# Kernel optimization log

Hardware: AMD Instinct MI355X
Metric: run time of the kernel (lower is better)

The kernel has to match this reference:

```python
"""One inference step of a 1-layer hybrid decoder (Hymba-style parallel head groups).

Each layer does the following.
- h = RMSNorm(x). One combined input projection h @ w_in of shape (D_MODEL, 4096) produces the
  HGRN2 group [q | f | i | g] (4 x 512) and the retention group [q | k | v | g] (4 x 512).
- HGRN2 group (4 heads, expand dim 128). f = lb + (1-lb)*sigmoid(W_f h) and k = 1 - f.
  The state update is S_t = diag(f_t) S_{t-1} + k_t i_t^T and the readout is o_t = S_t^T q_t.
  The readout then gets a per-head RMSNorm and a swish output gate.
- Retention group (4 heads, qk dim 128, v dim 128). Rotary positions are applied to q and k.
  Each head has a fixed decay gamma_h = 1 - 2^(-5-h), giving S_t = gamma S_{t-1} + k_t v_t^T
  and o_t = S_t^T q_t. The readout gets a per-head group norm and a swish gate.
- The two groups are concatenated (1024 wide) and passed through one output projection w_out;
  the result is added to the residual.
- h = RMSNorm(x), then up = h @ w_ffn_in of shape (2*D_FF). A causal depthwise conv of width 3
  over positions is applied to up, then u, g = split and the block output is
  (silu(g) * u) @ w_ffn_out, added to the residual.
- A final RMSNorm is applied after the last layer.
Both recurrences are computed chunkwise; within a chunk the decay is exact per token, so every
token reads exactly the state after itself (per-token causal).

Inputs:
  x_prompt (BATCH, SEQ, D_MODEL), positions 0..SEQ-1, starting from zero state.
  x_sample (DEC_BATCH, DEC_SEQ, D_MODEL), positions PAST_LEN..PAST_LEN+DEC_SEQ-1.
  state_hgrn (DEPTH, DEC_BATCH, H_A, DK_A, DV_A)
  state_ret  (DEPTH, DEC_BATCH, H_B, DK_B, DV_B)
  state_conv (DEPTH, DEC_BATCH, CONV_W-1, 2*D_FF): last 2 up-projected rows.
Returns (y_prompt, y_sample, new_hgrn_prompt, new_ret_prompt, new_conv_prompt,
         new_hgrn_sample, new_ret_sample, new_conv_sample):
  y_prompt (BATCH, SEQ, D_MODEL), y_sample (DEC_BATCH, DEC_SEQ, D_MODEL)
  new_hgrn_* (DEPTH, B, H_A, DK_A, DV_A), new_ret_* (DEPTH, B, H_B, DK_B, DV_B),
  new_conv_* (DEPTH, B, CONV_W-1, 2*D_FF), with B = BATCH or DEC_BATCH.
"""
import jax, jax.numpy as jnp
from jax import lax

D_MODEL = 1024
BATCH = 8
SEQ = 2048
DEPTH = 1
DEC_BATCH = 128
DEC_SEQ = 8
PAST_LEN = 16384

MIX_WIDTH = D_MODEL
A_WIDTH = MIX_WIDTH // 2
B_WIDTH = MIX_WIDTH - A_WIDTH
H_A = 4
DK_A = A_WIDTH // H_A
DV_A = A_WIDTH // H_A
H_B = 4
DK_B = B_WIDTH // H_B
DV_B = B_WIDTH // H_B
IN_WIDTH = 4 * A_WIDTH + 4 * B_WIDTH
D_FF = 2816
CONV_W = 3
CHUNK = 64
ROPE_BASE = 10000.0
EPS = 1e-6


F32 = jnp.float32


def _rmsnorm(x, w):
    xf = x.astype(F32)
    return xf * lax.rsqrt(jnp.mean(xf * xf, axis=-1, keepdims=True) + EPS) * w.astype(F32)


def _groupnorm(x, w):
    xf = x.astype(F32)
    mu = jnp.mean(xf, axis=-1, keepdims=True)
    xc = xf - mu
    return xc * lax.rsqrt(jnp.mean(xc * xc, axis=-1, keepdims=True) + EPS) * w.astype(F32)


def _heads(a, h):
    return a.reshape(a.shape[0], a.shape[1], h, -1)


def _rope(x, pos):
    half = x.shape[-1] // 2
    inv = 1.0 / (ROPE_BASE ** (jnp.arange(half, dtype=F32) / half))
    ang = pos.astype(F32)[:, None] * inv[None, :]
    cos = jnp.cos(ang)[None, :, None, :]
    sin = jnp.sin(ang)[None, :, None, :]
    x1, x2 = x[..., :half], x[..., half:]
    return jnp.concatenate([x1 * cos - x2 * sin, x1 * sin + x2 * cos], axis=-1)


def _chunk_len(t):
    return CHUNK if t % CHUNK == 0 else t


def _to_chunks(a, c):
    nb, nt, h, d = a.shape
    return a.reshape(nb, nt // c, c, h, d).transpose(1, 0, 3, 2, 4)


def _from_chunks(a):
    n, nb, h, c, d = a.shape
    return a.transpose(1, 0, 3, 2, 4).reshape(nb, n * c, h, d)


def _hgrn2_chunked(q, k, log_f, v, s0):
    """S_t = diag(f_t) S_{t-1} + k_t v_t^T, o_t = S_t^T q_t. q,k,log_f (B,T,H,DK); v (B,T,H,DV)."""
    c = _chunk_len(q.shape[1])
    mask = jnp.tril(jnp.ones((c, c), dtype=bool))[:, :, None]

    def step(S, inp):
        qq, kk, gg, vv = inp
        b = jnp.cumsum(gg, axis=2)
        rel = b[:, :, :, None, :] - b[:, :, None, :, :]
        dec = jnp.where(mask, jnp.exp(jnp.where(mask, rel, 0.0)), 0.0)
        scores = jnp.einsum('bhtd,bhsd,bhtsd->bhts', qq, kk, dec)
        o = (jnp.einsum('bhts,bhsv->bhtv', scores, vv)
             + jnp.einsum('bhtd,bhdv->bhtv', qq * jnp.exp(b), S))
        b_last = b[:, :, -1:, :]
        S_new = (jnp.exp(b_last[:, :, 0, :])[..., None] * S
                 + jnp.einsum('bhsd,bhsv->bhdv', kk * jnp.exp(b_last - b), vv))
        return S_new, o

    S, o = lax.scan(step, s0, (_to_chunks(q, c), _to_chunks(k, c), _to_chunks(log_f, c), _to_chunks(v, c)))
    return _from_chunks(o), S


def _retention_chunked(q, k, v, s0, log_gamma):
    """S_t = gamma S_{t-1} + k_t v_t^T, o_t = S_t^T q_t, per-head scalar gamma."""
    c = _chunk_len(q.shape[1])
    idx = jnp.arange(c, dtype=F32)
    rel = idx[:, None] - idx[None, :]
    causal = rel >= 0
    lg = log_gamma[:, None, None]
    dec = jnp.where(causal[None], jnp.exp(jnp.where(causal, rel, 0.0)[None] * lg), 0.0)
    inner = jnp.exp((idx + 1.0)[None, :] * log_gamma[:, None])[..., None]
    sdec = jnp.exp((c - 1.0 - idx)[None, :] * log_gamma[:, None])[..., None]
    cdec = jnp.exp(c * log_gamma)[:, None, None]

    def step(S, inp):
        qq, kk, vv = inp
        scores = jnp.einsum('bhtd,bhsd->bhts', qq, kk) * dec
        o = jnp.einsum('bhts,bhsv->bhtv', scores, vv) + jnp.einsum('bhtd,bhdv->bhtv', qq, S) * inner
        S_new = cdec * S + jnp.einsum('bhsd,bhsv->bhdv', kk * sdec, vv)
        return S_new, o

    S, o = lax.scan(step, s0, (_to_chunks(q, c), _to_chunks(k, c), _to_chunks(v, c)))
    return _from_chunks(o), S


def _token_mix(h, pos, s_a, s_b, w_in, lb, norm_a, norm_b, w_out):
    nb, nt, _ = h.shape
    proj = h @ w_in
    A, Bw = A_WIDTH, B_WIDTH
    qa, fa, ia, ga, qb, kb, vb, gb = jnp.split(
        proj, [A, 2 * A, 3 * A, 4 * A, 4 * A + Bw, 4 * A + 2 * Bw, 4 * A + 3 * Bw], axis=-1)
    lbh = lb.reshape(H_A, DK_A)
    f = lbh + (1.0 - lbh) * jax.nn.sigmoid(_heads(fa.astype(F32), H_A))
    oa, s_a_new = _hgrn2_chunked(_heads(qa.astype(F32), H_A), 1.0 - f, jnp.log(f),
                                 _heads(ia.astype(F32), H_A), s_a.astype(F32))
    oa = _rmsnorm(oa, norm_a) * jax.nn.silu(_heads(ga.astype(F32), H_A))
    log_gamma = jnp.log1p(-jnp.exp2(-5.0 - jnp.arange(H_B, dtype=F32)))
    qr = _rope(_heads(qb.astype(F32), H_B), pos)
    kr = _rope(_heads(kb.astype(F32), H_B), pos) * (DK_B ** -0.5)
    ob, s_b_new = _retention_chunked(qr, kr, _heads(vb.astype(F32), H_B), s_b.astype(F32), log_gamma)
    ob = _groupnorm(ob, norm_b) * jax.nn.silu(_heads(gb.astype(F32), H_B))
    o = jnp.concatenate([oa.reshape(nb, nt, A), ob.reshape(nb, nt, Bw)], axis=-1).astype(h.dtype)
    return o @ w_out, s_a_new, s_b_new


def _conv_ffn(h, buf, w_up, conv_w, conv_b, w_down):
    nt = h.shape[1]
    up = h @ w_up
    ext = jnp.concatenate([buf.astype(up.dtype), up], axis=1)
    c = conv_b + sum(ext[:, j:j + nt] * conv_w[j] for j in range(CONV_W))
    u, g = jnp.split(c, 2, axis=-1)
    return (jax.nn.silu(g) * u) @ w_down, ext[:, nt:]


def _trunk(x, pos, s_a, s_b, s_c, w_norm1, w_in, hgrn_lb, hgrn_norm_w, ret_norm_w, w_out,
           w_norm2, w_ffn_in, conv_w, conv_b, w_ffn_out, w_norm_f):
    lb_all = jnp.cumsum(jax.nn.softmax(hgrn_lb.astype(F32), axis=0), axis=0)
    na, nbs, nc = [], [], []
    for l in range(DEPTH):
        h = _rmsnorm(x, w_norm1[l]).astype(x.dtype)
        mix, sa, sb = _token_mix(h, pos, s_a[l], s_b[l], w_in[l], lb_all[l], hgrn_norm_w[l],
                                 ret_norm_w[l], w_out[l])
        x = x + mix
        h = _rmsnorm(x, w_norm2[l]).astype(x.dtype)
        ff, sc = _conv_ffn(h, s_c[l], w_ffn_in[l], conv_w[l], conv_b[l], w_ffn_out[l])
        x = x + ff
        na.append(sa); nbs.append(sb); nc.append(sc)
    y = _rmsnorm(x, w_norm_f).astype(x.dtype)
    return (y, jnp.stack(na).astype(x.dtype), jnp.stack(nbs).astype(x.dtype),
            jnp.stack(nc).astype(x.dtype))


def setup_inputs(seed: int = 0) -> dict:
    key = jax.random.key(seed)
    ks = jax.random.split(key, 20)
    nrm = jax.random.normal
    return {
        "x_prompt": nrm(ks[0], (BATCH, SEQ, D_MODEL), F32),
        "x_sample": nrm(ks[1], (DEC_BATCH, DEC_SEQ, D_MODEL), F32),
        "state_hgrn": 0.3 * nrm(ks[2], (DEPTH, DEC_BATCH, H_A, DK_A, DV_A), F32),
        "state_ret": 0.3 * nrm(ks[3], (DEPTH, DEC_BATCH, H_B, DK_B, DV_B), F32),
        "state_conv": nrm(ks[4], (DEPTH, DEC_BATCH, CONV_W - 1, 2 * D_FF), F32),
        "w_norm1": 1.0 + 0.02 * nrm(ks[5], (DEPTH, D_MODEL), F32),
        "w_in": nrm(ks[6], (DEPTH, D_MODEL, IN_WIDTH), F32) * D_MODEL ** -0.5,
        "hgrn_lb": 0.1 * nrm(ks[7], (DEPTH + 1, A_WIDTH), F32),
        "hgrn_norm_w": 1.0 + 0.02 * nrm(ks[8], (DEPTH, DV_A), F32),
        "ret_norm_w": 1.0 + 0.02 * nrm(ks[9], (DEPTH, DV_B), F32),
        "w_out": nrm(ks[10], (DEPTH, MIX_WIDTH, D_MODEL), F32) * MIX_WIDTH ** -0.5,
        "w_norm2": 1.0 + 0.02 * nrm(ks[11], (DEPTH, D_MODEL), F32),
        "w_ffn_in": nrm(ks[12], (DEPTH, D_MODEL, 2 * D_FF), F32) * D_MODEL ** -0.5,
        "conv_w": nrm(ks[13], (DEPTH, CONV_W, 2 * D_FF), F32) * CONV_W ** -0.5,
        "conv_b": 0.02 * nrm(ks[14], (DEPTH, 2 * D_FF), F32),
        "w_ffn_out": nrm(ks[15], (DEPTH, D_FF, D_MODEL), F32) * D_FF ** -0.5,
        "w_norm_f": 1.0 + 0.02 * nrm(ks[16], (D_MODEL,), F32),
    }


def reference(x_prompt, x_sample, state_hgrn, state_ret, state_conv, w_norm1, w_in, hgrn_lb,
              hgrn_norm_w, ret_norm_w, w_out, w_norm2, w_ffn_in, conv_w, conv_b, w_ffn_out,
              w_norm_f):
    nbp, ntp, _ = x_prompt.shape
    nts = x_sample.shape[1]
    pos_p = jnp.arange(ntp, dtype=jnp.int32)
    pos_s = PAST_LEN + jnp.arange(nts, dtype=jnp.int32)
    z_a = jnp.zeros((DEPTH, nbp, H_A, DK_A, DV_A), F32)
    z_b = jnp.zeros((DEPTH, nbp, H_B, DK_B, DV_B), F32)
    z_c = jnp.zeros((DEPTH, nbp, CONV_W - 1, 2 * D_FF), x_prompt.dtype)
    y_prompt, ha_p, rb_p, cv_p = _trunk(
        x_prompt, pos_p, z_a, z_b, z_c, w_norm1, w_in, hgrn_lb, hgrn_norm_w, ret_norm_w, w_out,
        w_norm2, w_ffn_in, conv_w, conv_b, w_ffn_out, w_norm_f)
    y_sample, ha_s, rb_s, cv_s = _trunk(
        x_sample, pos_s, state_hgrn, state_ret, state_conv, w_norm1, w_in, hgrn_lb, hgrn_norm_w,
        ret_norm_w, w_out, w_norm2, w_ffn_in, conv_w, conv_b, w_ffn_out, w_norm_f)
    return (y_prompt, y_sample, ha_p, rb_p, cv_p, ha_s, rb_s, cv_s)
```

## Files before the change

### kernel.hip

```cpp
#include <hip/hip_runtime.h>
#include <cstdio>
#include <cstdint>
namespace pg8 {
#define PG8_LAS __attribute__((address_space(3)))
typedef unsigned short bf16_t;
typedef short bf16x8 __attribute__((ext_vector_type(8)));
typedef float f32x4 __attribute__((ext_vector_type(4)));
typedef unsigned u32x4 __attribute__((ext_vector_type(4)));
typedef unsigned u32x2 __attribute__((ext_vector_type(2)));
constexpr int BM = 256, BK = 64, HALF = 128, HTB = HALF * BK * 2  , STAGE_BYTES = 8 * HTB, NXCD = 8, WGM = 8;

__host__ __device__ __forceinline__ int lds_byte(int r, int c) { const int st = (r >> 4) * 2 + (c >> 5), rr = r & 15, cc = c & 31, ob = rr * 64 + cc * 2; return st * 1024 + (ob ^ (((ob >> 9) & 1) << 5)); }
__host__ __device__ __forceinline__ void stage_rc(int b, int& R, int& C) { const int st = b / 1024, sb = b % 1024, swz = sb ^ (((sb >> 9) & 1) << 5); R = (st >> 1) * 16 + swz / 64; C = (st & 1) * 32 + (swz % 64) / 2; }
__host__ __device__ __forceinline__ int perm32(int rho) { const int n = rho >> 4, i = rho & 15; return 8 * (i >> 2) + 4 * n + (i & 3); }

struct Unit { int pm, pn; };
struct Gemm { const bf16_t* A; const bf16_t* Bt; int M, N, K; };

struct StaticOrder {
    int nM, nN, nwg, G, c;
    __host__ __device__ void init(int M, int N, int G_, int c_) { nM = M / BM; nN = N / BM; nwg = nM * nN; G = G_; c = c_; }
    __host__ __device__ bool next(int i, Unit& u) const {
        const long L = (long)i * G + c; if (L >= nwg) return false;
        int wgid = (int)L; { const int q = nwg / NXCD, r = nwg % NXCD, xcd = wgid % NXCD, off = wgid / NXCD; wgid = (xcd < r ? xcd * (q + 1) : r * (q + 1) + (xcd - r) * q) + off; }
        const int nig = WGM * nN, gid = wgid / nig, fm = gid * WGM, gsz = (nM - fm) < WGM ? (nM - fm) : WGM;
        u.pm = fm + ((wgid % nig) % gsz); u.pn = (wgid % nig) / gsz; return true;
    }
    __device__ __forceinline__ void a_ready(const Unit&) const {}
    __device__ __forceinline__ void done(const Unit&) const {}
};
typedef __bf16 bf16x2_t __attribute__((ext_vector_type(2)));
typedef float f32x2_t __attribute__((ext_vector_type(2)));
__device__ __forceinline__ unsigned cvt_pk_bf16(float lo, float hi) { const f32x2_t v = {lo, hi}; return __builtin_bit_cast(unsigned, __builtin_convertvector(v, bf16x2_t)); }
constexpr float RMS_EPS = 1e-6f;
struct EpiScaleBf16 {
    static constexpr bool PERM = true, AFTER_DRAIN = false;
    bf16_t* O; int ldc; const float* ss;
    __device__ __forceinline__ void operator()(const f32x4 (&acc)[2][2][4][2], const Unit& u, int wr, int wc, int fr, int fq) const {
        const int row0 = u.pm * BM + wr * 64 + fr, col0 = u.pn * BM + wc * 32 + 8 * fq;
#pragma unroll
        for (int ai = 0; ai < 2; ++ai)
#pragma unroll
// ... 9 lines not shown
    static constexpr bool PERM = false, AFTER_DRAIN = false;
    const float* Xp; const float* Xs; float* out; bf16_t* xb; float* ss;
    __device__ __forceinline__ void operator()(const f32x4 (&acc)[2][2][4][2], const Unit& u, int wr, int wc, int fr, int fq) const {
        const int row0 = u.pm * BM + wr * 64 + fr, col0 = u.pn * BM + wc * 32 + 4 * fq;
        const float* X = u.pm < 64 ? Xp : Xs - (size_t)16384 * 1024;
#pragma unroll
        for (int ai = 0; ai < 2; ++ai)
#pragma unroll
            for (int m = 0; m < 4; ++m) { const int row = row0 + ai * HALF + m * 16; const size_t off = (size_t)row * 1024 + col0; float sq = 0.f;
#pragma unroll
                for (int bj = 0; bj < 2; ++bj)
#pragma unroll
                    for (int n = 0; n < 2; ++n) { const f32x4 x = *(const f32x4*)(X + off + bj * HALF + n * 16) + acc[ai][bj][m][n];
                        *(f32x4*)(out + off + bj * HALF + n * 16) = x; sq += (x[0] * x[0] + x[1] * x[1]) + (x[2] * x[2] + x[3] * x[3]);
                        if (xb) { u32x2 w; w.x = cvt_pk_bf16(x[0], x[1]); w.y = cvt_pk_bf16(x[2], x[3]); *(u32x2*)(xb + off + bj * HALF + n * 16) = w; } }
                sq += __shfl_xor(sq, 16); sq += __shfl_xor(sq, 32);
                if (fq == 0) atomicAdd(ss + row, sq); }
    }
};

__device__ __forceinline__ float fexp2(float x) { return __builtin_amdgcn_exp2f(x); }
__device__ __forceinline__ float flog2(float x) { return __builtin_amdgcn_logf(x); }
__device__ __forceinline__ float frcp(float x) { return __builtin_amdgcn_rcpf(x); }
__device__ __forceinline__ float fsigmoid(float x) { return frcp(1.0f + fexp2(-1.4426950408889634f * x)); }
struct EpiPrep {
    static constexpr bool PERM = true, AFTER_DRAIN = false;
    bf16_t* RB; const float* ss; const float* LB; const float* ROPE; float* DVP; float* DVS;
    __device__ __forceinline__ void operator()(const f32x4 (&acc)[2][2][4][2], const Unit& u, int wr, int wc, int fr, int fq) const {
        asm volatile("" : "+v"(fr), "+v"(fq));
        const int kind = u.pn & 1, hp = u.pn >> 1;
        const int row0 = u.pm * BM + wr * 64 + fr, cp = wc * 32 + 8 * fq;
        const bool smp = u.pm >= 64;
// ... 122 lines not shown
                        if (m == 3 && fr >= 14) { float* rp = RAW + (size_t)(blk * 4 + fr - 12) * 5632 + u.pn * 256 + cp + 4 * n; *(f32x4*)rp = U; *(f32x4*)(rp + 128) = G;
                            if ((blk & 31) == 31) { float* cp_ = cvp + (size_t)((blk >> 5) * 2 + (fr - 14)) * 5632 + ch0; *(f32x4*)cp_ = U; *(f32x4*)(cp_ + 2816) = G; } }
                    }
                    const f32x4 cu = bu + wu[0] * u2 + wu[1] * u1 + wu[2] * U, cg = bg + wg[0] * g2 + wg[1] * g1 + wg[2] * G;
                    f32x4 a;
#pragma unroll
                    for (int e = 0; e < 4; ++e) a[e] = cg[e] * fsigmoid(cg[e]) * cu[e];
                    u32x2 w; w.x = cvt_pk_bf16(a[0], a[1]); w.y = cvt_pk_bf16(a[2], a[3]);
                    if (smp || m > 0 || fr >= 2) *(u32x2*)(ACT + (size_t)row * 2816 + ch0) = w;
                    Up = U; Gp = G;
                }
            }
        }
    }
};
template <class Epi, class Sched, bool ALIGN_EPI = false, bool SP2 = false, bool ABLK = false>
__device__ __forceinline__ void gemm_phase(PG8_LAS unsigned char* lds, const Gemm g, const Sched& S, const Epi& E) {
    int tid = threadIdx.x; asm volatile("" : "+v"(tid));
    const int wid = __builtin_amdgcn_readfirstlane(tid >> 6), lane = tid & 63, wr = wid >> 2, wc = wid & 3, fr = lane & 15, fq = lane >> 4;
    const int K = g.K, nt = K / BK;
    unsigned voffA[2], voffB[2];
#pragma unroll
    for (int i = 0; i < 2; ++i) { int R, C; stage_rc(tid * 16 + i * 8192, R, C); const int Rb = Epi::PERM ? ((R & ~31) + perm32(R & 31)) : R;
        voffA[i] = ABLK ? (unsigned)(((R >> 4) * (K >> 3) + (C >> 3)) * 256 + (R & 15) * 16) : (unsigned)(R * K + C) * 2u; voffB[i] = (unsigned)(Rb * K + C) * 2u; }
    const size_t kstep = (size_t)(BK * 2), kstepA = ABLK ? (size_t)(BK / 8) * 256 : kstep;
    const size_t hstep = (size_t)HALF * K * 2;
    const size_t tstep = 2 * hstep;
    const unsigned ldsw = (unsigned)wid * 1024u;
    const int aoff = lds_byte(wr * 64 + fr, fq * 8), boff = lds_byte(wc * 32 + fr, fq * 8);
#define PG8_SA(b, h) (((b) * 2 + (h)) * HTB)
#define PG8_SB(b, h) ((4 + (b) * 2 + (h)) * HTB)
#define PG8_STAGE(bufoff, gbase, voff) do { _Pragma("unroll") for (int _i = 0; _i < 2; ++_i) \
        __builtin_amdgcn_global_load_lds((const unsigned*)((const char*)(gbase) + (voff)[_i]), (PG8_LAS unsigned*)(lds + (bufoff) + ldsw + _i * 8192), 16, 0, 0); } while (0)
#define PG8_LDA(dst, b, h) do { _Pragma("unroll") for (int m = 0; m < 4; ++m) _Pragma("unroll") for (int k = 0; k < 2; ++k) dst[m][k] = *(const PG8_LAS bf16x8*)(lds + PG8_SA(b, h) + aoff + m * 2048 + k * 1024); } while (0)
#define PG8_LDB(dst, b, h) do { _Pragma("unroll") for (int n = 0; n < 2; ++n) _Pragma("unroll") for (int k = 0; k < 2; ++k) dst[n][k] = *(const PG8_LAS bf16x8*)(lds + PG8_SB(b, h) + boff + n * 2048 + k * 1024); } while (0)
#define PG8_MMA(ai, bj, At, Bt) do { __builtin_amdgcn_s_setprio(1); _Pragma("unroll") for (int m = 0; m < 4; ++m) _Pragma("unroll") for (int n = 0; n < 2; ++n) _Pragma("unroll") for (int k = 0; k < 2; ++k) \
        acc[ai][bj][m][n] = __builtin_amdgcn_mfma_f32_16x16x32_bf16(Bt[n][k], At[m][k], acc[ai][bj][m][n], 0, 0, 0); __builtin_amdgcn_s_setprio(0); } while (0)
#define PG8_WAIT_V(n) asm volatile("s_waitcnt vmcnt(" #n ")" ::: "memory")
#define PG8_WAIT_L(n) asm volatile("s_waitcnt lgkmcnt(" #n ")" ::: "memory")
#define PG8_BAR __builtin_amdgcn_s_barrier()
#define PG8_SCHED __builtin_amdgcn_sched_barrier(0)
    Unit cur, nxt; int ui = 0;
    if (!S.next(0, cur)) return;
    f32x4 acc[2][2][4][2];
#pragma unroll
    for (int a = 0; a < 2; ++a)
#pragma unroll
        for (int b = 0; b < 2; ++b)
#pragma unroll
            for (int m = 0; m < 4; ++m)
#pragma unroll
                for (int n = 0; n < 2; ++n) acc[a][b][m][n] = (f32x4){0.f, 0.f, 0.f, 0.f};
    bf16x8 At[4][2], B0[2][2], B1[2][2];
    const char* cA = (const char*)g.A + (size_t)cur.pm * tstep; const char* cB = (const char*)g.Bt + (size_t)cur.pn * tstep;
    S.a_ready(cur);
    if constexpr (SP2) {
        PG8_STAGE(PG8_SB(0, 0), cB, voffB); PG8_STAGE(PG8_SB(0, 1), cB + hstep, voffB); PG8_STAGE(PG8_SA(0, 0), cA, voffA); PG8_STAGE(PG8_SA(0, 1), cA + hstep, voffA);
        if (wr == 1) PG8_BAR;
        PG8_WAIT_V(2); PG8_BAR;
        PG8_STAGE(PG8_SB(1, 0), cB + kstep, voffB); PG8_STAGE(PG8_SA(1, 0), cA + kstepA, voffA); PG8_STAGE(PG8_SB(1, 1), cB + hstep + kstep, voffB);
        PG8_WAIT_V(6); PG8_BAR;
    } else {
        PG8_STAGE(PG8_SB(0, 0), cB, voffB); PG8_STAGE(PG8_SA(0, 0), cA, voffA); PG8_STAGE(PG8_SB(0, 1), cB + hstep, voffB); PG8_STAGE(PG8_SA(0, 1), cA + hstep, voffA);
        if (wr == 1) PG8_BAR;
        PG8_WAIT_V(4); PG8_BAR;
        PG8_STAGE(PG8_SB(1, 0), cB + kstep, voffB); PG8_STAGE(PG8_SA(1, 0), cA + kstepA, voffA); PG8_STAGE(PG8_SB(1, 1), cB + hstep + kstep, voffB);
        PG8_WAIT_V(6); PG8_BAR;
    }
    for (;;) {
        const bool has_next = S.next(ui + 1, nxt);
        const char* nA = has_next ? (const char*)g.A + (size_t)nxt.pm * tstep : cA; const char* nB = has_next ? (const char*)g.Bt + (size_t)nxt.pn * tstep : cB;
        for (int t = 0; t < nt; t += 2) {
            const bool last = (t == nt - 2);
            const char* a1 = cA + (size_t)(t + 1) * kstepA;
            const char* a2 = last ? nA : cA + (size_t)(t + 2) * kstepA; const char* b2 = last ? nB : cB + (size_t)(t + 2) * kstep;
            const char* a3 = a2 + kstepA; const char* b3 = b2 + kstep;
            if (last && has_next) S.a_ready(nxt);
            if constexpr (SP2) {
            PG8_LDB(B0, 0, 0); PG8_LDB(B1, 0, 1); PG8_SCHED; PG8_LDA(At, 0, 0); PG8_STAGE(PG8_SA(1, 1), a1 + hstep, voffA);
            PG8_WAIT_V(8); PG8_WAIT_L(0); PG8_BAR; PG8_MMA(0, 0, At, B0); PG8_MMA(0, 1, At, B1); PG8_BAR; PG8_SCHED;
            PG8_LDA(At, 0, 1); PG8_STAGE(PG8_SB(0, 0), b2, voffB); PG8_STAGE(PG8_SB(0, 1), b2 + hstep, voffB); PG8_STAGE(PG8_SA(0, 0), a2, voffA);
            PG8_WAIT_V(8); PG8_WAIT_L(0); PG8_BAR; PG8_MMA(1, 0, At, B0); PG8_MMA(1, 1, At, B1); PG8_BAR; PG8_SCHED;
            PG8_LDB(B0, 1, 0); PG8_LDB(B1, 1, 1); PG8_SCHED; PG8_LDA(At, 1, 0); PG8_STAGE(PG8_SA(0, 1), a2 + hstep, voffA);
            PG8_WAIT_V(8); PG8_WAIT_L(0); PG8_BAR; PG8_MMA(0, 0, At, B0); PG8_MMA(0, 1, At, B1); PG8_BAR; PG8_SCHED;
            PG8_LDA(At, 1, 1); PG8_STAGE(PG8_SB(1, 0), b3, voffB); PG8_STAGE(PG8_SB(1, 1), b3 + hstep, voffB); PG8_STAGE(PG8_SA(1, 0), a3, voffA);
            PG8_WAIT_V(8); PG8_WAIT_L(0); PG8_BAR; PG8_MMA(1, 0, At, B0); PG8_MMA(1, 1, At, B1); PG8_BAR; PG8_SCHED;
// ... 51 lines not shown
constexpr int TP = 2048, NBP = 8, TS = 8, NBS = 128, PAST = 16384;
constexpr int INW = 4096, DFF = 2816, UPW = 5632, HD = 128, NH = 4;
constexpr size_t MiB = 1u << 20, KiB = 1024;
constexpr size_t WS_CTL = 0, CTL_ZERO_BYTES = 320 * KiB;
constexpr size_t WS_SS2 = 64 * KiB, WS_SS3 = 192 * KiB;
constexpr size_t WS_WIN = 1 * MiB, WS_WOUT = 9 * MiB, WS_WUP = 11 * MiB, WS_WDN = 22 * MiB;
constexpr size_t WS_ROPE = 28 * MiB;
constexpr size_t WS_SS1 = 30 * MiB;
constexpr size_t WS_LB = 30 * MiB + 96 * KiB;
constexpr size_t WS_DVP = 30 * MiB + 128 * KiB;
constexpr size_t WS_DVS = 30 * MiB + 640 * KiB;
constexpr size_t WS_XB = 32 * MiB;
constexpr size_t WS_PROJ = 66 * MiB;
constexpr size_t WS_OHAT = 202 * MiB;
constexpr size_t WS_RAW = 66 * MiB, WS_ACT = 160 * MiB;
constexpr size_t WS_END = 256 * MiB;
static_assert(WS_WDN + (size_t)D * DFF * 2 <= WS_ROPE && WS_ROPE + 2056 * 64 * 8 <= WS_SS1 && WS_SS1 + M * 4 <= WS_XB && WS_XB + (size_t)M * D * 2 <= WS_PROJ, "ws map 1");
static_assert(WS_PROJ + (size_t)M * INW * 2 <= WS_OHAT && WS_OHAT + (size_t)M * D * 2 <= WS_END && WS_RAW + (size_t)(M / 64) * 4 * UPW * 4 <= WS_ACT && WS_ACT + (size_t)M * DFF * 2 <= WS_END, "ws map 2");
constexpr int CW_TMO = 0, CW_CODE = 1, CW_BAR = 4096;
constexpr int RING_OFF = 0, RING_BYTES = 131072;
constexpr int LDSCTL_OFF = RING_BYTES, MISC_OFF = LDSCTL_OFF + 320;
constexpr int LDS_BYTES = 163840;
constexpr int RQK_OFF = 0, RV_OFF = 98304, RP_OFF = MISC_OFF + 128, RP_STRIDE = 144, RP_BYTES = 64 * RP_STRIDE, RSTAT_OFF = RP_OFF + 2 * RP_BYTES, RSTAT_BYTES = 4096, RDVEC_OFF = RSTAT_OFF + 2 * RSTAT_BYTES, R_END = RDVEC_OFF + 1536;
static_assert(RP_OFF % 16 == 0 && R_END <= LDS_BYTES, "LDS map");
#define GAS __attribute__((address_space(1)))
#define LAS __attribute__((address_space(3)))
typedef unsigned short bf16;
typedef unsigned v4u __attribute__((ext_vector_type(4)));
typedef unsigned v2u __attribute__((ext_vector_type(2)));
typedef float f32x4 __attribute__((ext_vector_type(4)));
typedef GAS unsigned gu32;
#define RLX_AGENT __ATOMIC_RELAXED, __HIP_MEMORY_SCOPE_AGENT
#define LDS_WAIT() asm volatile("s_waitcnt lgkmcnt(0)" ::: "memory")
#define VM_WAIT() asm volatile("s_waitcnt vmcnt(0)" ::: "memory")
// ... 293 lines not shown
    RBAR();
#undef ABL_ON
#undef REC_ROW0
#undef REC_UB
#undef REC_HEAD
#undef REC_LOADQK
#undef REC_STOREQK
#undef REC_LOADV
#undef REC_STOREV
#undef REC_LOADG
#undef REC_LOADS
#undef REC_PTILE
#undef REC_PHASE1
}

struct Args { const float* in[17]; float* out; unsigned char* ws; };
__global__ void __launch_bounds__(NWAVES * 64, 2) hyb_fwd(Args args) {
    extern __shared__ __attribute__((aligned(16))) unsigned char lds_raw[];
    LAS unsigned char* lds = (LAS unsigned char*)lds_raw;
    volatile LAS unsigned* MISC = (volatile LAS unsigned*)(lds + MISC_OFF);
    const int tid = threadIdx.x, lane = tid & 63, wave = __builtin_amdgcn_readfirstlane(tid >> 6);
    const int G = gridDim.x; const int bx = blockIdx.x; const int vcu = (G % 8 == 0) ? (bx % 8) * (G / 8) + bx / 8 : bx;
    unsigned char* ws = args.ws;
    gu32* ctl = (gu32*)(ws + WS_CTL);
    const float* x_prompt = args.in[0]; const float* x_sample = args.in[1]; const float* state_hgrn = args.in[2]; const float* state_ret = args.in[3]; const float* state_conv = args.in[4];
    const float* w_norm1 = args.in[5]; const float* w_in = args.in[6]; const float* hgrn_lb = args.in[7]; const float* hgrn_norm_w = args.in[8]; const float* ret_norm_w = args.in[9];
    const float* w_out = args.in[10]; const float* w_norm2 = args.in[11]; const float* w_ffn_in = args.in[12]; const float* conv_w = args.in[13]; const float* conv_b = args.in[14];
    const float* w_ffn_out = args.in[15]; const float* w_norm_f = args.in[16];
    float* out_y = args.out;
    float* out_hgp = out_y + (size_t)M * D; float* out_rtp = out_hgp + (size_t)NBP * NH * HD * HD; float* out_cvp = out_rtp + (size_t)NBP * NH * HD * HD;
    float* out_hgs = out_cvp + (size_t)NBP * 2 * UPW; float* out_rts = out_hgs + (size_t)NBS * NH * HD * HD; float* out_cvs = out_rts + (size_t)NBS * NH * HD * HD;
    bf16* WIN = (bf16*)(ws + WS_WIN); bf16* WOUT = (bf16*)(ws + WS_WOUT); bf16* WUP = (bf16*)(ws + WS_WUP); bf16* WDN = (bf16*)(ws + WS_WDN);
    float2* ROPE = (float2*)(ws + WS_ROPE); float* LBT = (float*)(ws + WS_LB); float* DVP = (float*)(ws + WS_DVP); float* DVS = (float*)(ws + WS_DVS); float* SS1 = (float*)(ws + WS_SS1); float* SS2 = (float*)(ws + WS_SS2); float* SS3 = (float*)(ws + WS_SS3);
    bf16* XB = (bf16*)(ws + WS_XB); bf16* PROJ = (bf16*)(ws + WS_PROJ); bf16* OHAT = (bf16*)(ws + WS_OHAT); float* RAW = (float*)(ws + WS_RAW); bf16* ACT = (bf16*)(ws + WS_ACT);

    for (int u = tid; u < (LDS_BYTES - LDSCTL_OFF) / 4; u += NWAVES * 64) ((LAS unsigned*)(lds + LDSCTL_OFF))[u] = 0u;
    __syncthreads();
    XcdBarrier bar = xcd_barrier_post((unsigned*)(ctl + CW_BAR), MISC + 8);
    const int gw = vcu * NWAVES + wave, NGW = G * NWAVES;

#if PH_MASK & 1
    _Pragma("unroll") for (int rep_ = 0; rep_ < REPS(0); ++rep_) {
    {
        LAS float* scr = (LAS float*)(lds + RING_OFF + wave * 16384);
        constexpr int I_IN = (D / 64) * (INW / 32), I_OUT = (D / 64) * (D / 32), I_UP = (D / 64) * (UPW / 32), I_DN = (DFF / 64) * (D / 32);
        constexpr int NITEMS = I_IN + I_OUT + I_UP + I_DN;
        for (int it = gw; it < NITEMS; it += NGW) {
            int r = it;
            if (r < I_IN) { p0_transpose_item<2>(w_in, D, INW, WIN, w_norm1, scr, r, lane); continue; } r -= I_IN;
            if (r < I_OUT) { p0_transpose_item<0>(w_out, D, D, WOUT, nullptr, scr, r, lane); continue; } r -= I_OUT;
            if (r < I_UP) { p0_transpose_item<1>(w_ffn_in, D, UPW, WUP, w_norm2, scr, r, lane); continue; } r -= I_UP;
            p0_transpose_item<0>(w_ffn_out, DFF, D, WDN, nullptr, scr, r, lane);
        }
        for (int m = gw; m < M; m += NGW) x_row_to_bf16(m < MP ? x_prompt + (size_t)m * D : x_sample + (size_t)(m - MP) * D, XB + (size_t)m * D, SS1 + m, lane);
        if (bx == 0) { const float a0 = hgrn_lb[tid], a1 = hgrn_lb[512 + tid]; const float mx = fmaxf(a0, a1), e0 = expf(a0 - mx), e1 = expf(a1 - mx); LBT[tid] = e0 / (e0 + e1); }
        for (int i = vcu * 512 + tid; i < 2056 * 64; i += G * 512) {
            const int p = i >> 6, j = i & 63; const int pos = p < 2048 ? p : PAST + (p - 2048);
            const double inv = exp2(-(double)j * (13.287712379549449 / 64.0));
            float c, s; sincos_acc((double)pos * inv, c, s); ROPE[i] = make_float2(c, s);
        }
    }
    xcd_barrier(bar);

    }
#endif
#if PH_MASK & 2
    _Pragma("unroll") for (int rep_ = 0; rep_ < REPS(1); ++rep_) {
    {
        pg8::Gemm g{XB, WIN, M, INW, D}; pg8::StaticOrder S; S.init(M, INW, G, bx);
        pg8::EpiPrep E{PROJ, SS1, LBT, (const float*)ROPE, DVP, DVS};
        pg8::gemm_phase<pg8::EpiPrep, pg8::StaticOrder, true, true>(lds + RING_OFF, g, S, E);
    }
    xcd_barrier(bar);

    }
#endif
#if PH_MASK & 4
    _Pragma("unroll") for (int rep_ = 0; rep_ < REPS(2); ++rep_) {
    {
        if (bx < 64) { if (rep_ == 0) {
            const int b = (bx >> 2) & 7, h = bx & 3;
            if (bx < 32) rec_core<false, false>(lds, PROJ, DVP, hgrn_norm_w, nullptr, out_hgp + (size_t)(b * 4 + h) * HD * HD, OHAT, (bf16*)SS1, h, b, 0, 32);
            else rec_core<true, false>(lds, PROJ, DVP, ret_norm_w, nullptr, out_rtp + (size_t)(b * 4 + h) * HD * HD, OHAT, (bf16*)SS1, h, b, 0, 32);
        } else if (REP_SEL & 1) {
            const int b = (bx >> 2) & 7, h = bx & 3; float* sdum = (float*)(ws + 236 * MiB) + (size_t)bx * HD * HD;
            if (bx < 32) rec_core<false, false, REP_ABL>(lds, PROJ, DVP, hgrn_norm_w, nullptr, sdum, XB, (bf16*)SS1, h, b, 0, 32);
            else rec_core<true, false, REP_ABL>(lds, PROJ, DVP, ret_norm_w, nullptr, sdum, XB, (bf16*)SS1, h, b, 0, 32);
        } } else if (rep_ == 0 || (REP_SEL & 2)) {
            const int idx = bx - 64, nw_ = G - 64;
            const int cnt = idx < 512 ? (512 - idx + nw_ - 1) / nw_ : 0;
            if (cnt > 0) { rec_core<false, true>(lds, PROJ, DVS, hgrn_norm_w, state_hgrn, out_hgs, OHAT, (bf16*)SS1, 0, idx, nw_, cnt);
                           rec_core<true, true>(lds, PROJ, DVS, ret_norm_w, state_ret, out_rts, OHAT, (bf16*)SS1, 0, idx, nw_, cnt); }
        }
    }
    xcd_barrier(bar);

    }
#endif
#if PH_MASK & 8
    {
        pg8::Gemm g{OHAT, WOUT, M, D, D}; pg8::StaticOrder S; S.init(M, D, G, bx);
        pg8::EpiResF32 E{x_prompt, x_sample, out_y, XB, SS2};
        pg8::gemm_phase<pg8::EpiResF32, pg8::StaticOrder, true, true, true>(lds + RING_OFF, g, S, E);
    }
    xcd_barrier(bar);

#endif
#if PH_MASK & 16
    _Pragma("unroll") for (int rep_ = 0; rep_ < REPS(4); ++rep_) {
    {
        pg8::Gemm g{XB, WUP, M, UPW, D}; pg8::StaticOrder S; S.init(M, UPW, G, bx);
        pg8::EpiConvAct E{ACT, SS2, conv_w, conv_b, state_conv, RAW, out_cvp, out_cvs};
        pg8::gemm_phase<pg8::EpiConvAct, pg8::StaticOrder, true, true>(lds + RING_OFF, g, S, E);
    }
    xcd_barrier(bar);
    }

#endif
#if PH_MASK & 32
    {
        pg8::Gemm g{ACT, WDN, M, D, DFF}; pg8::StaticOrder S; S.init(M, D, G, bx);
        {
            pg8::Unit u0; const bool has = S.next(0, u0);
            if (has && u0.pm < 64) {
                for (int it = tid; it < 8 * 704; it += NWAVES * 64) {
                    const int cgp = it % 704, kj = it / 704, k = kj >> 1, j = kj & 1, blk = u0.pm * 4 + k;
                    const int tile = cgp >> 5, c4 = (cgp & 31) * 4, pcol = tile * 256 + c4, ch = tile * 128 + c4;
                    const bool first = (blk & 31) == 0;
                    const float* cur = RAW + (size_t)(blk * 4 + j) * UPW + pcol;
                    const float* p1 = first ? cur : (j == 0 ? RAW + (size_t)((blk - 1) * 4 + 3) * UPW + pcol : RAW + (size_t)(blk * 4) * UPW + pcol);
                    const float* p2 = first ? cur : (j == 0 ? RAW + (size_t)((blk - 1) * 4 + 2) * UPW + pcol : RAW + (size_t)((blk - 1) * 4 + 3) * UPW + pcol);
                    if (first && j == 1) p1 = RAW + (size_t)(blk * 4) * UPW + pcol;
                    const float z1 = (first && j == 0) ? 0.f : 1.f, z2 = first ? 0.f : 1.f;
                    const f32x4 cu_ = *(const f32x4*)cur, cg_ = *(const f32x4*)(cur + 128), u1 = *(const f32x4*)p1 * z1, g1 = *(const f32x4*)(p1 + 128) * z1, u2 = *(const f32x4*)p2 * z2, g2 = *(const f32x4*)(p2 + 128) * z2;
                    const f32x4 cu = *(const f32x4*)(conv_b + ch) + *(const f32x4*)(conv_w + ch) * u2 + *(const f32x4*)(conv_w + UPW + ch) * u1 + *(const f32x4*)(conv_w + 2 * UPW + ch) * cu_;
                    const f32x4 cg = *(const f32x4*)(conv_b + DFF + ch) + *(const f32x4*)(conv_w + DFF + ch) * g2 + *(const f32x4*)(conv_w + UPW + DFF + ch) * g1 + *(const f32x4*)(conv_w + 2 * UPW + DFF + ch) * cg_;
                    v2u ow; ow.x = pk2(silu_f(cg[0]) * cu[0], silu_f(cg[1]) * cu[1]); ow.y = pk2(silu_f(cg[2]) * cu[2], silu_f(cg[3]) * cu[3]);
                    *(v2u*)(ACT + (size_t)(blk * 64 + j) * DFF + ch) = ow;
                }
            }
            VM_WAIT(); __syncthreads();
        }
        pg8::EpiResF32 E{out_y, out_y + (size_t)MP * D, out_y, nullptr, SS3};
        pg8::gemm_phase<pg8::EpiResF32, pg8::StaticOrder, true, true>(lds + RING_OFF, g, S, E);
    }
    xcd_barrier(bar);

#endif
#if PH_MASK & 64
    for (int m = gw; m < M; m += NGW) {
        const float r = 1.0f / sqrtf(SS3[m] * (1.0f / D) + 1e-6f);
        GAS f32x4* xr = (GAS f32x4*)(out_y + (size_t)m * D) + lane; const GAS f32x4* wf = (const GAS f32x4*)w_norm_f + lane;
#pragma unroll
        for (int j = 0; j < 4; ++j) { const f32x4 v = xr[64 * j], w = wf[64 * j]; xr[64 * j] = v * r * w; }
    }
#endif
}

extern "C" void kernel_launch(void* const* d_in, const int* in_sizes, int n_in, void* d_out, int out_size, void* d_ws, size_t ws_size, hipStream_t stream) {
    static int grid = 0;
    if (grid == 0) {
        if (n_in != 17 || ws_size < WS_END) { fprintf(stderr, "kernel_launch: unexpected inputs (n_in %d, ws %zu); nothing launched\n", n_in, ws_size); grid = -1; return; }
        int dev = 0, cus = 0, per_cu = 0;
        if (hipGetDevice(&dev) != hipSuccess || hipDeviceGetAttribute(&cus, hipDeviceAttributeMultiprocessorCount, dev) != hipSuccess) { grid = -1; return; }
        if (hipFuncSetAttribute((const void*)hyb_fwd, hipFuncAttributeMaxDynamicSharedMemorySize, LDS_BYTES) != hipSuccess) { fprintf(stderr, "kernel_launch: hipFuncSetAttribute failed\n"); grid = -1; return; }
        if (hipOccupancyMaxActiveBlocksPerMultiprocessor(&per_cu, (const void*)hyb_fwd, NWAVES * 64, LDS_BYTES) != hipSuccess || per_cu < 1)
            fprintf(stderr, "kernel_launch: note: occupancy query reports %d workgroups per CU\n", per_cu);
        (void)hipGetLastError();
        grid = cus;
// ... 9 lines not shown
```

Measured before the change: 959.4 us.

## Overlap decode-batch GEMMs with prompt recurrence and split-K the decode down-projection

The decode (sample) rows are pulled out of the global input-projection and output-projection GEMMs. Workgroups not busy with the prompt recurrence now compute them, with a local sub-barrier, alongside the decode recurrence, and the remaining weight transposes are moved into the same idle workgroups. The decode down-projection is split over K into 11 fp32 slabs that the final RMSNorm pass reduces, and the norm now recomputes the sum of squares itself instead of relying on atomics. The aim is to fill idle CUs during the long prompt recurrence and to give the skinny decode GEMMs more parallelism. The cost is extra slab traffic, a spin-wait barrier, and more complex scheduling.

Measured after the change: 912.8 us. 4.9% less time.

```diff
diff --git a/kernel.hip b/kernel.hip
--- a/kernel.hip
+++ b/kernel.hip
@@ -14,18 +14,24 @@
 __host__ __device__ __forceinline__ void stage_rc(int b, int& R, int& C) { const int st = b / 1024, sb = b % 1024, swz = sb ^ (((sb >> 9) & 1) << 5); R = (st >> 1) * 16 + swz / 64; C = (st & 1) * 32 + (swz % 64) / 2; }
 __host__ __device__ __forceinline__ int perm32(int rho) { const int n = rho >> 4, i = rho & 15; return 8 * (i >> 2) + 4 * n + (i & 3); }
 
-struct Unit { int pm, pn; };
-struct Gemm { const bf16_t* A; const bf16_t* Bt; int M, N, K; };
+struct Unit { int pm, pn, ks; };
+struct Gemm { const bf16_t* A; const bf16_t* Bt; int M, N, K, ld; };
 
 struct StaticOrder {
     int nM, nN, nwg, G, c;
-    __host__ __device__ void init(int M, int N, int G_, int c_) { nM = M / BM; nN = N / BM; nwg = nM * nN; G = G_; c = c_; }
-    __host__ __device__ bool next(int i, Unit& u) const {
+    __host__ __device__ __forceinline__ void init(int M, int N, int G_, int c_) { nM = M / BM; nN = N / BM; nwg = nM * nN; G = G_; c = c_; }
+    __host__ __device__ __forceinline__ bool next(int i, Unit& u) const {
         const long L = (long)i * G + c; if (L >= nwg) return false;
         int wgid = (int)L; { const int q = nwg / NXCD, r = nwg % NXCD, xcd = wgid % NXCD, off = wgid / NXCD; wgid = (xcd < r ? xcd * (q + 1) : r * (q + 1) + (xcd - r) * q) + off; }
         const int nig = WGM * nN, gid = wgid / nig, fm = gid * WGM, gsz = (nM - fm) < WGM ? (nM - fm) : WGM;
-        u.pm = fm + ((wgid % nig) % gsz); u.pn = (wgid % nig) / gsz; return true;
-    }
+        u.pm = fm + ((wgid % nig) % gsz); u.pn = (wgid % nig) / gsz; u.ks = 0; return true;
+    }
+    __device__ __forceinline__ void a_ready(const Unit&) const {}
+    __device__ __forceinline__ void done(const Unit&) const {}
+};
+struct SplitKOrder {
+    int pm0, nm, nn, nks, G, c;
+    __device__ __forceinline__ bool next(int i, Unit& u) const { const int L = i * G + c; if (L >= nm * nn * nks) return false; u.ks = L % nks; const int t = L / nks; u.pn = t % nn; u.pm = pm0 + t / nn; return true; }
     __device__ __forceinline__ void a_ready(const Unit&) const {}
     __device__ __forceinline__ void done(const Unit&) const {}
 };
@@ -65,8 +71,7 @@
                     for (int n = 0; n < 2; ++n) { const f32x4 x = *(const f32x4*)(X + off + bj * HALF + n * 16) + acc[ai][bj][m][n];
                         *(f32x4*)(out + off + bj * HALF + n * 16) = x; sq += (x[0] * x[0] + x[1] * x[1]) + (x[2] * x[2] + x[3] * x[3]);
                         if (xb) { u32x2 w; w.x = cvt_pk_bf16(x[0], x[1]); w.y = cvt_pk_bf16(x[2], x[3]); *(u32x2*)(xb + off + bj * HALF + n * 16) = w; } }
-                sq += __shfl_xor(sq, 16); sq += __shfl_xor(sq, 32);
-                if (fq == 0) atomicAdd(ss + row, sq); }
+                if (ss) { sq += __shfl_xor(sq, 16); sq += __shfl_xor(sq, 32); if (fq == 0) atomicAdd(ss + row, sq); } }
     }
 };
 
@@ -219,17 +224,34 @@
         }
     }
 };
+
+struct EpiSlab {
+    static constexpr bool PERM = false, AFTER_DRAIN = false;
+    float* slab; int pm0, ldc; size_t slab_stride;
+    __device__ __forceinline__ void operator()(const f32x4 (&acc)[2][2][4][2], const Unit& u, int wr, int wc, int fr, int fq) const {
+        const int row0 = (u.pm - pm0) * BM + wr * 64 + fr, col0 = u.pn * BM + wc * 32 + 4 * fq;
+        float* base = slab + (size_t)u.ks * slab_stride;
+#pragma unroll
+        for (int ai = 0; ai < 2; ++ai)
+#pragma unroll
+            for (int m = 0; m < 4; ++m) { float* rowp = base + (size_t)(row0 + ai * HALF + m * 16) * ldc + col0;
+#pragma unroll
+                for (int bj = 0; bj < 2; ++bj)
+#pragma unroll
+                    for (int n = 0; n < 2; ++n) *(f32x4*)(rowp + bj * HALF + n * 16) = acc[ai][bj][m][n]; }
+    }
+};
 template <class Epi, class Sched, bool ALIGN_EPI = false, bool SP2 = false, bool ABLK = false>
 __device__ __forceinline__ void gemm_phase(PG8_LAS unsigned char* lds, const Gemm g, const Sched& S, const Epi& E) {
     int tid = threadIdx.x; asm volatile("" : "+v"(tid));
     const int wid = __builtin_amdgcn_readfirstlane(tid >> 6), lane = tid & 63, wr = wid >> 2, wc = wid & 3, fr = lane & 15, fq = lane >> 4;
-    const int K = g.K, nt = K / BK;
+    const int K = g.K, ld = g.ld, nt = K / BK;
     unsigned voffA[2], voffB[2];
 #pragma unroll
     for (int i = 0; i < 2; ++i) { int R, C; stage_rc(tid * 16 + i * 8192, R, C); const int Rb = Epi::PERM ? ((R & ~31) + perm32(R & 31)) : R;
-        voffA[i] = ABLK ? (unsigned)(((R >> 4) * (K >> 3) + (C >> 3)) * 256 + (R & 15) * 16) : (unsigned)(R * K + C) * 2u; voffB[i] = (unsigned)(Rb * K + C) * 2u; }
+        voffA[i] = ABLK ? (unsigned)(((R >> 4) * (ld >> 3) + (C >> 3)) * 256 + (R & 15) * 16) : (unsigned)(R * ld + C) * 2u; voffB[i] = (unsigned)(Rb * ld + C) * 2u; }
     const size_t kstep = (size_t)(BK * 2), kstepA = ABLK ? (size_t)(BK / 8) * 256 : kstep;
-    const size_t hstep = (size_t)HALF * K * 2;
+    const size_t hstep = (size_t)HALF * ld * 2, sstep = (size_t)K * 2;
     const size_t tstep = 2 * hstep;
     const unsigned ldsw = (unsigned)wid * 1024u;
     const int aoff = lds_byte(wr * 64 + fr, fq * 8), boff = lds_byte(wc * 32 + fr, fq * 8);
@@ -257,7 +279,7 @@
 #pragma unroll
                 for (int n = 0; n < 2; ++n) acc[a][b][m][n] = (f32x4){0.f, 0.f, 0.f, 0.f};
     bf16x8 At[4][2], B0[2][2], B1[2][2];
-    const char* cA = (const char*)g.A + (size_t)cur.pm * tstep; const char* cB = (const char*)g.Bt + (size_t)cur.pn * tstep;
+    const char* cA = (const char*)g.A + (size_t)cur.pm * tstep + (size_t)cur.ks * sstep; const char* cB = (const char*)g.Bt + (size_t)cur.pn * tstep + (size_t)cur.ks * sstep;
     S.a_ready(cur);
     if constexpr (SP2) {
         PG8_STAGE(PG8_SB(0, 0), cB, voffB); PG8_STAGE(PG8_SB(0, 1), cB + hstep, voffB); PG8_STAGE(PG8_SA(0, 0), cA, voffA); PG8_STAGE(PG8_SA(0, 1), cA + hstep, voffA);
@@ -274,7 +296,7 @@
     }
     for (;;) {
         const bool has_next = S.next(ui + 1, nxt);
-        const char* nA = has_next ? (const char*)g.A + (size_t)nxt.pm * tstep : cA; const char* nB = has_next ? (const char*)g.Bt + (size_t)nxt.pn * tstep : cB;
+        const char* nA = has_next ? (const char*)g.A + (size_t)nxt.pm * tstep + (size_t)nxt.ks * sstep : cA; const char* nB = has_next ? (const char*)g.Bt + (size_t)nxt.pn * tstep + (size_t)nxt.ks * sstep : cB;
         for (int t = 0; t < nt; t += 2) {
             const bool last = (t == nt - 2);
             const char* a1 = cA + (size_t)(t + 1) * kstepA;
@@ -356,10 +378,12 @@
 constexpr size_t WS_PROJ = 66 * MiB;
 constexpr size_t WS_OHAT = 202 * MiB;
 constexpr size_t WS_RAW = 66 * MiB, WS_ACT = 160 * MiB;
+constexpr size_t WS_SLAB = 96 * MiB;
 constexpr size_t WS_END = 256 * MiB;
 static_assert(WS_WDN + (size_t)D * DFF * 2 <= WS_ROPE && WS_ROPE + 2056 * 64 * 8 <= WS_SS1 && WS_SS1 + M * 4 <= WS_XB && WS_XB + (size_t)M * D * 2 <= WS_PROJ, "ws map 1");
 static_assert(WS_PROJ + (size_t)M * INW * 2 <= WS_OHAT && WS_OHAT + (size_t)M * D * 2 <= WS_END && WS_RAW + (size_t)(M / 64) * 4 * UPW * 4 <= WS_ACT && WS_ACT + (size_t)M * DFF * 2 <= WS_END, "ws map 2");
-constexpr int CW_TMO = 0, CW_CODE = 1, CW_BAR = 4096;
+static_assert(WS_RAW + (size_t)(M / 64) * 4 * UPW * 4 <= WS_SLAB && WS_SLAB + (size_t)11 * MS * D * 4 <= WS_ACT, "ws map 3");
+constexpr int CW_TMO = 0, CW_CODE = 1, CW_BAR = 4096, CW_SUB = 8192;
 constexpr int RING_OFF = 0, RING_BYTES = 131072;
 constexpr int LDSCTL_OFF = RING_BYTES, MISC_OFF = LDSCTL_OFF + 320;
 constexpr int LDS_BYTES = 163840;
@@ -683,6 +707,16 @@
 #undef REC_PHASE1
 }
 
+__device__ __forceinline__ void sub_barrier(gu32* word, unsigned want) {
+    VM_WAIT(); __syncthreads();
+    if (threadIdx.x == 0) {
+        __builtin_amdgcn_fence(__ATOMIC_RELEASE, "agent"); asm volatile("s_waitcnt vmcnt(0)" ::: "memory");
+        __hip_atomic_fetch_add(word, 1u, RLX_AGENT);
+        unsigned sp = 0; while (__hip_atomic_load(word, RLX_AGENT) < want) { __builtin_amdgcn_s_sleep(2); if (++sp > (1u << 22)) break; }
+        __builtin_amdgcn_fence(__ATOMIC_ACQUIRE, "agent"); asm volatile("s_waitcnt vmcnt(0)" ::: "memory");
+    }
+    __syncthreads();
+}
 struct Args { const float* in[17]; float* out; unsigned char* ws; };
 __global__ void __launch_bounds__(NWAVES * 64, 2) hyb_fwd(Args args) {
     extern __shared__ __attribute__((aligned(16))) unsigned char lds_raw[];
@@ -701,7 +735,7 @@
     float* out_hgs = out_cvp + (size_t)NBP * 2 * UPW; float* out_rts = out_hgs + (size_t)NBS * NH * HD * HD; float* out_cvs = out_rts + (size_t)NBS * NH * HD * HD;
     bf16* WIN = (bf16*)(ws + WS_WIN); bf16* WOUT = (bf16*)(ws + WS_WOUT); bf16* WUP = (bf16*)(ws + WS_WUP); bf16* WDN = (bf16*)(ws + WS_WDN);
     float2* ROPE = (float2*)(ws + WS_ROPE); float* LBT = (float*)(ws + WS_LB); float* DVP = (float*)(ws + WS_DVP); float* DVS = (float*)(ws + WS_DVS); float* SS1 = (float*)(ws + WS_SS1); float* SS2 = (float*)(ws + WS_SS2); float* SS3 = (float*)(ws + WS_SS3);
-    bf16* XB = (bf16*)(ws + WS_XB); bf16* PROJ = (bf16*)(ws + WS_PROJ); bf16* OHAT = (bf16*)(ws + WS_OHAT); float* RAW = (float*)(ws + WS_RAW); bf16* ACT = (bf16*)(ws + WS_ACT);
+    bf16* XB = (bf16*)(ws + WS_XB); bf16* PROJ = (bf16*)(ws + WS_PROJ); bf16* OHAT = (bf16*)(ws + WS_OHAT); float* RAW = (float*)(ws + WS_RAW); bf16* ACT = (bf16*)(ws + WS_ACT); float* SLAB = (float*)(ws + WS_SLAB);
 
     for (int u = tid; u < (LDS_BYTES - LDSCTL_OFF) / 4; u += NWAVES * 64) ((LAS unsigned*)(lds + LDSCTL_OFF))[u] = 0u;
     __syncthreads();
@@ -712,15 +746,8 @@
     _Pragma("unroll") for (int rep_ = 0; rep_ < REPS(0); ++rep_) {
     {
         LAS float* scr = (LAS float*)(lds + RING_OFF + wave * 16384);
-        constexpr int I_IN = (D / 64) * (INW / 32), I_OUT = (D / 64) * (D / 32), I_UP = (D / 64) * (UPW / 32), I_DN = (DFF / 64) * (D / 32);
-        constexpr int NITEMS = I_IN + I_OUT + I_UP + I_DN;
-        for (int it = gw; it < NITEMS; it += NGW) {
-            int r = it;
-            if (r < I_IN) { p0_transpose_item<2>(w_in, D, INW, WIN, w_norm1, scr, r, lane); continue; } r -= I_IN;
-            if (r < I_OUT) { p0_transpose_item<0>(w_out, D, D, WOUT, nullptr, scr, r, lane); continue; } r -= I_OUT;
-            if (r < I_UP) { p0_transpose_item<1>(w_ffn_in, D, UPW, WUP, w_norm2, scr, r, lane); continue; } r -= I_UP;
-            p0_transpose_item<0>(w_ffn_out, DFF, D, WDN, nullptr, scr, r, lane);
-        }
+        constexpr int I_IN = (D / 64) * (INW / 32);
+        for (int it = gw; it < I_IN; it += NGW) p0_transpose_item<2>(w_in, D, INW, WIN, w_norm1, scr, it, lane);
         for (int m = gw; m < M; m += NGW) x_row_to_bf16(m < MP ? x_prompt + (size_t)m * D : x_sample + (size_t)(m - MP) * D, XB + (size_t)m * D, SS1 + m, lane);
         if (bx == 0) { const float a0 = hgrn_lb[tid], a1 = hgrn_lb[512 + tid]; const float mx = fmaxf(a0, a1), e0 = expf(a0 - mx), e1 = expf(a1 - mx); LBT[tid] = e0 / (e0 + e1); }
         for (int i = vcu * 512 + tid; i < 2056 * 64; i += G * 512) {
@@ -736,7 +763,7 @@
 #if PH_MASK & 2
     _Pragma("unroll") for (int rep_ = 0; rep_ < REPS(1); ++rep_) {
     {
-        pg8::Gemm g{XB, WIN, M, INW, D}; pg8::StaticOrder S; S.init(M, INW, G, bx);
+        pg8::Gemm g{XB, WIN, MP, INW, D, D}; pg8::StaticOrder S; S.init(MP, INW, G, bx);
         pg8::EpiPrep E{PROJ, SS1, LBT, (const float*)ROPE, DVP, DVS};
         pg8::gemm_phase<pg8::EpiPrep, pg8::StaticOrder, true, true>(lds + RING_OFF, g, S, E);
     }
@@ -749,17 +776,42 @@
     {
         if (bx < 64) { if (rep_ == 0) {
             const int b = (bx >> 2) & 7, h = bx & 3;
-            if (bx < 32) rec_core<false, false>(lds, PROJ, DVP, hgrn_norm_w, nullptr, out_hgp + (size_t)(b * 4 + h) * HD * HD, OHAT, (bf16*)SS1, h, b, 0, 32);
-            else rec_core<true, false>(lds, PROJ, DVP, ret_norm_w, nullptr, out_rtp + (size_t)(b * 4 + h) * HD * HD, OHAT, (bf16*)SS1, h, b, 0, 32);
+            if (bx < 32) rec_core<false, false>(lds, PROJ, DVP, hgrn_norm_w, nullptr, out_hgp + (size_t)(b * 4 + h) * HD * HD, OHAT, (bf16*)(ws + 240 * MiB), h, b, 0, 32);
+            else rec_core<true, false>(lds, PROJ, DVP, ret_norm_w, nullptr, out_rtp + (size_t)(b * 4 + h) * HD * HD, OHAT, (bf16*)(ws + 240 * MiB), h, b, 0, 32);
         } else if (REP_SEL & 1) {
             const int b = (bx >> 2) & 7, h = bx & 3; float* sdum = (float*)(ws + 236 * MiB) + (size_t)bx * HD * HD;
             if (bx < 32) rec_core<false, false, REP_ABL>(lds, PROJ, DVP, hgrn_norm_w, nullptr, sdum, XB, (bf16*)SS1, h, b, 0, 32);
             else rec_core<true, false, REP_ABL>(lds, PROJ, DVP, ret_norm_w, nullptr, sdum, XB, (bf16*)SS1, h, b, 0, 32);
-        } } else if (rep_ == 0 || (REP_SEL & 2)) {
+        } } else if (rep_ == 0) {
             const int idx = bx - 64, nw_ = G - 64;
-            const int cnt = idx < 512 ? (512 - idx + nw_ - 1) / nw_ : 0;
-            if (cnt > 0) { rec_core<false, true>(lds, PROJ, DVS, hgrn_norm_w, state_hgrn, out_hgs, OHAT, (bf16*)SS1, 0, idx, nw_, cnt);
-                           rec_core<true, true>(lds, PROJ, DVS, ret_norm_w, state_ret, out_rts, OHAT, (bf16*)SS1, 0, idx, nw_, cnt); }
+            {
+                LAS float* scr = (LAS float*)(lds + RING_OFF + wave * 16384);
+                constexpr int I_OUT = (D / 64) * (D / 32), I_UP = (D / 64) * (UPW / 32), I_DN = (DFF / 64) * (D / 32);
+                for (int it = idx * NWAVES + wave; it < I_OUT + I_UP + I_DN; it += nw_ * NWAVES) {
+                    int r = it;
+                    if (r < I_OUT) { p0_transpose_item<0>(w_out, D, D, WOUT, nullptr, scr, r, lane); continue; } r -= I_OUT;
+                    if (r < I_UP) { p0_transpose_item<1>(w_ffn_in, D, UPW, WUP, w_norm2, scr, r, lane); continue; } r -= I_UP;
+                    p0_transpose_item<0>(w_ffn_out, DFF, D, WDN, nullptr, scr, r, lane);
+                }
+                __syncthreads();
+            }
+            {
+                pg8::Gemm g{XB, WIN, M, INW, D, D}; pg8::SplitKOrder S{64, 4, 16, 1, nw_, idx};
+                pg8::EpiPrep E{PROJ, SS1, LBT, (const float*)ROPE, DVP, DVS};
+                pg8::gemm_phase<pg8::EpiPrep, pg8::SplitKOrder, true, true>(lds + RING_OFF, g, S, E);
+            }
+            sub_barrier(ctl + CW_SUB, (unsigned)nw_);
+            {
+                const int cnt = idx < 512 ? (512 - idx + nw_ - 1) / nw_ : 0;
+                if (cnt > 0) { rec_core<false, true>(lds, PROJ, DVS, hgrn_norm_w, state_hgrn, out_hgs, OHAT, (bf16*)(ws + 240 * MiB), 0, idx, nw_, cnt);
+                               rec_core<true, true>(lds, PROJ, DVS, ret_norm_w, state_ret, out_rts, OHAT, (bf16*)(ws + 240 * MiB), 0, idx, nw_, cnt); }
+            }
+            sub_barrier(ctl + CW_SUB, 2u * (unsigned)nw_);
+            {
+                pg8::Gemm g{OHAT, WOUT, M, D, D, D}; pg8::SplitKOrder S{64, 4, 4, 1, nw_, idx};
+                pg8::EpiResF32 E{x_prompt, x_sample, out_y, XB, SS2};
+                pg8::gemm_phase<pg8::EpiResF32, pg8::SplitKOrder, true, true, true>(lds + RING_OFF, g, S, E);
+            }
         }
     }
     xcd_barrier(bar);
@@ -768,17 +820,25 @@
 #endif
 #if PH_MASK & 8
     {
-        pg8::Gemm g{OHAT, WOUT, M, D, D}; pg8::StaticOrder S; S.init(M, D, G, bx);
+        pg8::Gemm g{OHAT, WOUT, MP, D, D, D}; pg8::StaticOrder S; S.init(MP, D, G, bx);
         pg8::EpiResF32 E{x_prompt, x_sample, out_y, XB, SS2};
         pg8::gemm_phase<pg8::EpiResF32, pg8::StaticOrder, true, true, true>(lds + RING_OFF, g, S, E);
     }
     xcd_barrier(bar);
+#if REP_MASK & 8
+    {
+        pg8::Gemm g{OHAT, WOUT, M, D, D, D}; pg8::StaticOrder S; S.init(M, D, G, bx);
+        pg8::EpiResF32 E{x_prompt, x_sample, (float*)(ws + WS_PROJ), nullptr, nullptr};
+        pg8::gemm_phase<pg8::EpiResF32, pg8::StaticOrder, true, true, true>(lds + RING_OFF, g, S, E);
+    }
+    xcd_barrier(bar);
+#endif
 
 #endif
 #if PH_MASK & 16
     _Pragma("unroll") for (int rep_ = 0; rep_ < REPS(4); ++rep_) {
     {
-        pg8::Gemm g{XB, WUP, M, UPW, D}; pg8::StaticOrder S; S.init(M, UPW, G, bx);
+        pg8::Gemm g{XB, WUP, M, UPW, D, D}; pg8::StaticOrder S; S.init(M, UPW, G, bx);
         pg8::EpiConvAct E{ACT, SS2, conv_w, conv_b, state_conv, RAW, out_cvp, out_cvs};
         pg8::gemm_phase<pg8::EpiConvAct, pg8::StaticOrder, true, true>(lds + RING_OFF, g, S, E);
     }
@@ -788,7 +848,7 @@
 #endif
 #if PH_MASK & 32
     {
-        pg8::Gemm g{ACT, WDN, M, D, DFF}; pg8::StaticOrder S; S.init(M, D, G, bx);
+        pg8::Gemm g{ACT, WDN, MP, D, DFF, DFF}; pg8::StaticOrder S; S.init(MP, D, G, bx);
         {
             pg8::Unit u0; const bool has = S.next(0, u0);
             if (has && u0.pm < 64) {
@@ -810,18 +870,49 @@
             }
             VM_WAIT(); __syncthreads();
         }
-        pg8::EpiResF32 E{out_y, out_y + (size_t)MP * D, out_y, nullptr, SS3};
+        pg8::EpiResF32 E{out_y, out_y + (size_t)MP * D, out_y, nullptr, nullptr};
         pg8::gemm_phase<pg8::EpiResF32, pg8::StaticOrder, true, true>(lds + RING_OFF, g, S, E);
     }
+    {
+        pg8::Gemm g{ACT, WDN, M, D, 256, DFF}; pg8::SplitKOrder S{64, 4, 4, 11, G, bx};
+        pg8::EpiSlab E{SLAB, 64, D, (size_t)MS * D};
+        pg8::gemm_phase<pg8::EpiSlab, pg8::SplitKOrder, true, true>(lds + RING_OFF, g, S, E);
+    }
     xcd_barrier(bar);
+#if REP_MASK & 32
+    {
+        pg8::Gemm g{ACT, WDN, MP, D, DFF, DFF}; pg8::StaticOrder S; S.init(MP, D, G, bx);
+        pg8::EpiResF32 E{out_y, out_y + (size_t)MP * D, (float*)(ws + WS_XB), nullptr, nullptr};
+        pg8::gemm_phase<pg8::EpiResF32, pg8::StaticOrder, true, true>(lds + RING_OFF, g, S, E);
+    }
+    xcd_barrier(bar);
+#endif
+#if REP_MASK & 64
+    {
+        pg8::Gemm g{ACT, WDN, M, D, 256, DFF}; pg8::SplitKOrder S{64, 4, 4, 11, G, bx};
+        pg8::EpiSlab E{SLAB, 64, D, (size_t)MS * D};
+        pg8::gemm_phase<pg8::EpiSlab, pg8::SplitKOrder, true, true>(lds + RING_OFF, g, S, E);
+    }
+    xcd_barrier(bar);
+#endif
 
 #endif
 #if PH_MASK & 64
     for (int m = gw; m < M; m += NGW) {
-        const float r = 1.0f / sqrtf(SS3[m] * (1.0f / D) + 1e-6f);
         GAS f32x4* xr = (GAS f32x4*)(out_y + (size_t)m * D) + lane; const GAS f32x4* wf = (const GAS f32x4*)w_norm_f + lane;
-#pragma unroll
-        for (int j = 0; j < 4; ++j) { const f32x4 v = xr[64 * j], w = wf[64 * j]; xr[64 * j] = v * r * w; }
+        f32x4 v[4]; float s = 0.f;
+#pragma unroll
+        for (int j = 0; j < 4; ++j) v[j] = xr[64 * j];
+        if (m >= MP) {
+#pragma unroll
+            for (int ks = 0; ks < 11; ++ks) { const GAS f32x4* sl = (const GAS f32x4*)(SLAB + (size_t)ks * MS * D + (size_t)(m - MP) * D) + lane;
+#pragma unroll
+                for (int j = 0; j < 4; ++j) v[j] += sl[64 * j]; } }
+#pragma unroll
+        for (int j = 0; j < 4; ++j) s += (v[j].x * v[j].x + v[j].y * v[j].y) + (v[j].z * v[j].z + v[j].w * v[j].w);
+        const float r = 1.0f / sqrtf(wave_sum(s) * (1.0f / D) + 1e-6f);
+#pragma unroll
+        for (int j = 0; j < 4; ++j) xr[64 * j] = v[j] * r * wf[64 * j];
     }
 #endif
 }
```
